# Optimization experiments

Hardware: AMD Instinct MI355X
Metric: run time of the kernel (lower is better)

## Reference

```python
import jax
import jax.numpy as jnp
from jax import lax

D_MODEL = 2048
BATCH = 1
SEQ = 8192
DEPTH = 2

EPS = 1e-6
Q_BLOCK = 128
NEG_INF = -1e30
FORCE = 1e9
NSA_HEADS = 16
NSA_GROUPS = 2
NSA_HPG = NSA_HEADS // NSA_GROUPS
NSA_DK = 64
NSA_DV = 64
NSA_CMP_HID = 64
CMP_LEN = 32
CMP_STRIDE = 16
SLC_LEN = 64
SLC_TOPK = 16
WINDOW = 512
MLA_HEADS = 8
Q_LORA = 512
KV_LORA = 512
QK_NOPE = 128
QK_ROPE = 64
V_HEAD = 128
ROPE_THETA = 10000.0
RWKV_HEAD = 64
RWKV_HEADS = D_MODEL // RWKV_HEAD
DECAY_LORA = 96
A_LORA = 96
LNX_EPS = 64e-5
NSA_Q_W = NSA_HEADS * NSA_DK
NSA_KV_W = 6 * NSA_GROUPS * NSA_DK
NSA_G_W = 3 * NSA_HEADS
NSA_Z_W = NSA_HEADS * NSA_DV
MLA_QA_W = Q_LORA
MLA_KVA_W = KV_LORA + QK_ROPE
MLA_Z_W = MLA_HEADS * V_HEAD
IN0_SIZES = (NSA_Q_W, NSA_KV_W, NSA_G_W, NSA_Z_W, MLA_QA_W, MLA_KVA_W, MLA_Z_W)
IN0_W = NSA_Q_W + NSA_KV_W + NSA_G_W + NSA_Z_W + MLA_QA_W + MLA_KVA_W + MLA_Z_W
MIX0_W = NSA_HEADS * NSA_DV + MLA_HEADS * V_HEAD


def rmsnorm(x, g):
    xf = x.astype(jnp.float32)
    y = xf * lax.rsqrt(jnp.mean(xf * xf, axis=-1, keepdims=True) + EPS)
    return (y * g.astype(jnp.float32)).astype(x.dtype)


def masked_softmax(s, mask, axis=-1):
    s = jnp.where(mask, s.astype(jnp.float32), NEG_INF)
    p = jax.nn.softmax(s, axis=axis)
    return jnp.where(mask, p, 0.0)


def alibi_slopes(n):
    return 2.0 ** (-8.0 * jnp.arange(1, n + 1, dtype=jnp.float32) / n)


def rope_angles(S, dim):
    inv = ROPE_THETA ** (-jnp.arange(0, dim, 2, dtype=jnp.float32) / dim)
    ang = jnp.arange(S, dtype=jnp.float32)[:, None] * inv[None]
    return jnp.cos(ang), jnp.sin(ang)


def apply_rope(x, cos, sin):
    x1, x2 = jnp.split(x.astype(jnp.float32), 2, axis=-1)
    extra = x.ndim - 3
    cos = cos.reshape(cos.shape[0], *([1] * extra), cos.shape[-1])
    sin = sin.reshape(sin.shape[0], *([1] * extra), sin.shape[-1])
    return jnp.concatenate([x1 * cos - x2 * sin, x1 * sin + x2 * cos], axis=-1).astype(x.dtype)


def split_cols(x, sizes):
    offs, acc = [], 0
    for s in sizes[:-1]:
        acc += s
        offs.append(acc)
    return jnp.split(x, offs, axis=-1)


def nsa_attention(q, kc, vc, ks, vs, kw, vw, gates,
                  pe_k, w1_k, b1_k, w2_k, pe_v, w1_v, b1_v, w2_v):
    B, S = q.shape[0], q.shape[1]
    G, HPG, DK = NSA_GROUPS, NSA_HPG, NSA_DK
    n_cmp = (S - CMP_LEN) // CMP_STRIDE + 1
    n_slc = S // SLC_LEN
    top = min(SLC_TOPK, n_slc)
    idx = jnp.arange(n_cmp)[:, None] * CMP_STRIDE + jnp.arange(CMP_LEN)[None]

    def compress(t, pe, w1, b1, w2):
        blk = t[:, idx] + pe[None, None, :, None, :]
        hid = jax.nn.silu(jnp.einsum('bnlgd,lde->bnge', blk, w1) + b1)
        return jnp.einsum('bnge,ed->bngd', hid, w2)

    k_cmp = compress(kc, pe_k, w1_k, b1_k, w2_k)
    v_cmp = compress(vc, pe_v, w1_v, b1_v, w2_v)
    cmp_start = jnp.arange(n_cmp) * CMP_STRIDE
    cmp_end = cmp_start + CMP_LEN - 1
    slc_start = jnp.arange(n_slc) * SLC_LEN
    overlap = ((cmp_start[:, None] < slc_start[None] + SLC_LEN)
               & (cmp_start[:, None] + CMP_LEN > slc_start[None])).astype(jnp.float32)
    ks_blk = ks.reshape(B, n_slc, SLC_LEN, G, DK).transpose(0, 3, 1, 2, 4)
    vs_blk = vs.reshape(B, n_slc, SLC_LEN, G, DK).transpose(0, 3, 1, 2, 4)
    pad = ((0, 0), (WINDOW, 0), (0, 0), (0, 0))
    kw_pad = jnp.pad(kw, pad)
    vw_pad = jnp.pad(vw, pad)
    slopes = alibi_slopes(NSA_HEADS).reshape(G, HPG)
    scale = DK ** -0.5
    qg = q.reshape(B, S, G, HPG, DK)
    gg = gates.reshape(B, S, G, HPG, 3)
    bidx = jnp.arange(B)[:, None, None, None]
    gidx = jnp.arange(G)[None, :, None, None]
    jb = jnp.arange(n_slc)

    def block(nb):
        start = nb * Q_BLOCK
        qb = lax.dynamic_slice_in_dim(qg, start, Q_BLOCK, axis=1)
        gb = lax.dynamic_slice_in_dim(gg, start, Q_BLOCK, axis=1)
        t = start + jnp.arange(Q_BLOCK)
        tf = t.astype(jnp.float32)
        s = jnp.einsum('bqghd,bngd->bghqn', qb, k_cmp).astype(jnp.float32) * scale
        s = s - slopes[None, :, :, None, None] * (tf[:, None] - cmp_end[None].astype(jnp.float32))
        p_cmp = masked_softmax(s, cmp_end[None] <= t[:, None])
        o_cmp = jnp.einsum('bghqn,bngd->bqghd', p_cmp.astype(v_cmp.dtype), v_cmp)
        imp = jnp.einsum('bghqn,nj->bgqj', p_cmp, overlap)
        cur = t // SLC_LEN
        forced = (jb[None] == 0) | (jb[None] == cur[:, None]) | (jb[None] == cur[:, None] - 1)
        imp = jnp.where(forced, FORCE, imp)
        imp = jnp.where(slc_start[None] <= t[:, None], imp, NEG_INF)
        _, sel = lax.top_k(imp, top)
        k_sel = ks_blk[bidx, gidx, sel]
        v_sel = vs_blk[bidx, gidx, sel]
        pos = sel[..., None] * SLC_LEN + jnp.arange(SLC_LEN)
        dist = t[None, None, :, None, None] - pos
        s = jnp.einsum('bqghd,bgqnld->bghqnl', qb, k_sel).astype(jnp.float32) * scale
        s = s - slopes[None, :, :, None, None, None] * dist[:, :, None].astype(jnp.float32)
        p = masked_softmax(s, (dist >= 0)[:, :, None], axis=(-2, -1))
        o_slc = jnp.einsum('bghqnl,bgqnld->bqghd', p.astype(v_sel.dtype), v_sel)
        kwb = lax.dynamic_slice_in_dim(kw_pad, start, WINDOW + Q_BLOCK, axis=1)
        vwb = lax.dynamic_slice_in_dim(vw_pad, start, WINDOW + Q_BLOCK, axis=1)
        spos = start - WINDOW + jnp.arange(WINDOW + Q_BLOCK)
        d = t[:, None] - spos[None]
        s = jnp.einsum('bqghd,bkgd->bghqk', qb, kwb).astype(jnp.float32) * scale
        s = s - slopes[None, :, :, None, None] * d.astype(jnp.float32)
        mw = (d >= 0) & (d < WINDOW) & (spos[None] >= 0)
        p = masked_softmax(s, mw)
        o_win = jnp.einsum('bghqk,bkgd->bqghd', p.astype(vwb.dtype), vwb)
        return gb[..., 0:1] * o_cmp + gb[..., 1:2] * o_slc + gb[..., 2:3] * o_win

    out = lax.map(block, jnp.arange(S // Q_BLOCK))
    return out.transpose(1, 0, 2, 3, 4, 5).reshape(B, S, NSA_HEADS * NSA_DV)


def mla_attention(q_a, kv_a, qa_g, w_qb, kva_g, w_kvb):
    B, S = q_a.shape[0], q_a.shape[1]
    q = (rmsnorm(q_a, qa_g) @ w_qb).reshape(B, S, MLA_HEADS, QK_NOPE + QK_ROPE)
    q_nope, q_pe = q[..., :QK_NOPE], q[..., QK_NOPE:]
    c_kv, k_pe = kv_a[..., :KV_LORA], kv_a[..., KV_LORA:]
    kv = (rmsnorm(c_kv, kva_g) @ w_kvb).reshape(B, S, MLA_HEADS, QK_NOPE + V_HEAD)
    k_nope, v = kv[..., :QK_NOPE], kv[..., QK_NOPE:]
    cos, sin = rope_angles(S, QK_ROPE)
    q_pe = apply_rope(q_pe, cos, sin)
    k_pe = apply_rope(k_pe, cos, sin)
    scale = (QK_NOPE + QK_ROPE) ** -0.5
    kpos = jnp.arange(S)

    def block(nb):
        start = nb * Q_BLOCK
        qn = lax.dynamic_slice_in_dim(q_nope, start, Q_BLOCK, axis=1)
        qp = lax.dynamic_slice_in_dim(q_pe, start, Q_BLOCK, axis=1)
        t = start + jnp.arange(Q_BLOCK)
        s = (jnp.einsum('bqhd,bkhd->bhqk', qn, k_nope)
             + jnp.einsum('bqhd,bkd->bhqk', qp, k_pe)).astype(jnp.float32) * scale
        p = masked_softmax(s, kpos[None] <= t[:, None])
        return jnp.einsum('bhqk,bkhd->bqhd', p.astype(v.dtype), v)

    out = lax.map(block, jnp.arange(S // Q_BLOCK))
    return out.transpose(1, 0, 2, 3, 4).reshape(B, S, MLA_HEADS * V_HEAD)


def hybrid_attention_mixer(h, w_in, w_out, pe_k, w1_k, b1_k, w2_k, pe_v, w1_v, b1_v, w2_v,
                           qa_g, w_qb, kva_g, w_kvb):
    B, S, _ = h.shape
    proj = h @ w_in
    nsa_q, nsa_kv, nsa_g, nsa_z, mla_qa, mla_kva, mla_z = split_cols(proj, IN0_SIZES)
    q = nsa_q.reshape(B, S, NSA_HEADS, NSA_DK)
    kv6 = nsa_kv.reshape(B, S, 6, NSA_GROUPS, NSA_DK)
    gates = jax.nn.sigmoid(nsa_g).reshape(B, S, NSA_HEADS, 3)
    o_nsa = nsa_attention(q, kv6[:, :, 0], kv6[:, :, 1], kv6[:, :, 2], kv6[:, :, 3],
                          kv6[:, :, 4], kv6[:, :, 5], gates,
                          pe_k, w1_k, b1_k, w2_k, pe_v, w1_v, b1_v, w2_v)
    o_mla = mla_attention(mla_qa, mla_kva, qa_g, w_qb, kva_g, w_kvb)
    y = jnp.concatenate([o_nsa * jax.nn.silu(nsa_z), o_mla * jax.nn.silu(mla_z)], axis=-1)
    return y @ w_out


def rwkv7_mixer(h, mu, w_r, w_k, w_v, w_z, w_o, w0, w1, w2, a0, a1, a2, k_k, k_a, r_k, lnx_g, lnx_b):
    B, S, D = h.shape
    H, N = RWKV_HEADS, RWKV_HEAD
    xx = jnp.pad(h, ((0, 0), (1, 0), (0, 0)))[:, :-1] - h
    xr, xw, xk, xv, xa, xz = [h + xx * mu[i] for i in range(6)]
    r = xr @ w_r
    k = xk @ w_k
    v = xv @ w_v
    z = xz @ w_z
    w = -jax.nn.softplus(-(w0 + jnp.tanh(xw @ w1) @ w2)) - 0.5
    decay = jnp.exp(-jnp.exp(w.astype(jnp.float32)))
    a = jax.nn.sigmoid(a0 + (xa @ a1) @ a2)

    def heads(t):
        return t.reshape(B, S, H, N).astype(jnp.float32)

    kk = heads(k * k_k)
    kk = kk / jnp.maximum(jnp.sqrt(jnp.sum(kk * kk, axis=-1, keepdims=True)), 1e-12)
    k = k * (1.0 + (a - 1.0) * k_a)
    r_h, k_h, v_h, a_h, w_h = heads(r), heads(k), heads(v), heads(a), heads(decay)

    def step(state, inp):
        r_t, w_t, k_t, v_t, kk_t, a_t = inp
        sa = jnp.einsum('bhvk,bhk->bhv', state, -kk_t)
        state = (state * w_t[:, :, None, :] + sa[..., None] * (kk_t * a_t)[:, :, None, :]
                 + v_t[..., None] * k_t[:, :, None, :])
        return state, jnp.einsum('bhvk,bhk->bhv', state, r_t)

    xs = tuple(t.transpose(1, 0, 2, 3) for t in (r_h, w_h, k_h, v_h, kk, a_h))
    s0 = jnp.zeros((B, H, N, N), jnp.float32)
    _, y = lax.scan(step, s0, xs)
    y = y.transpose(1, 0, 2, 3)
    mean = jnp.mean(y, axis=-1, keepdims=True)
    var = jnp.mean((y - mean) ** 2, axis=-1, keepdims=True)
    y = ((y - mean) * lax.rsqrt(var + LNX_EPS)).reshape(B, S, D) * lnx_g + lnx_b
    bonus = jnp.sum(r_h * k_h * r_k.reshape(H, N), axis=-1, keepdims=True) * v_h
    y = y + bonus.reshape(B, S, D)
    y = (y * jax.nn.silu(z.astype(jnp.float32))).astype(h.dtype)
    return y @ w_o


def setup_inputs(seed: int = 0) -> dict:
    key = jax.random.key(seed)
    keys = iter(jax.random.split(key, 64))
    D = D_MODEL
    E = (DEPTH + 1) // 2
    O = DEPTH // 2

    def nrm(shape, scale):
        return jax.random.normal(next(keys), shape, jnp.float32) * scale

    def uni(shape, lo, hi):
# ... rest of the reference not shown
```

## Files before the change

kernel.hip:

```cpp
#include <hip/hip_runtime.h>
#include <hip/hip_cooperative_groups.h>
#include <stdint.h>
#include <stdio.h>
namespace cg = cooperative_groups;

typedef unsigned short bf16_t;
using bf16x8 = __attribute__((ext_vector_type(8))) short;
using f32x4 = __attribute__((ext_vector_type(4))) float;

#ifndef PROBE
#define PROBE 0
#endif
#define S_ 8192
#define D_ 2048
#define NTHR 512

struct Params {
  const float* in[37];
  float* out;
  char* ws;
};
typedef const __attribute__((address_space(4))) Params* KP;

constexpr size_t MBy = 1u << 20;
// ... 887 lines not shown
          bf16_t* dst = km + ((size_t)hd * S_ + t) * 192 + 128;
          dst[ii] = o1; dst[32 + ii] = o2;
        }
      }
    }
  }
}

template <int DQK, int NCT>
__device__ __forceinline__ void qk_step(const bf16_t* __restrict__ Kb, int ldk, int kb, const bf16x8 (&qf)[DQK / 32][NCT],
                                        f32x4 (&s)[2][NCT], int r, int quad) {
#pragma unroll
  for (int sub = 0; sub < 2; sub++) {
    const bf16_t* kp = Kb + (size_t)(kb + sub * 16 + r) * ldk + quad * 8;
#pragma unroll
    for (int ct = 0; ct < NCT; ct++) s[sub][ct] = f32x4{0.f, 0.f, 0.f, 0.f};
#pragma unroll
    for (int ks = 0; ks < DQK / 32; ks++) {
      bf16x8 kf = *(const bf16x8*)(kp + ks * 32);
#pragma unroll
      for (int ct = 0; ct < NCT; ct++) s[sub][ct] = mfma_bf16(kf, qf[ks][ct], s[sub][ct]);
    }
  }
}

template <int DV, int NCT>
__device__ __forceinline__ void pv_step(const bf16_t* __restrict__ VT, size_t ldv, int kb, const bf16x8 (&pf)[NCT],
                                        f32x4 (&o)[DV / 16][NCT], int r, int quad) {
#pragma unroll
  for (int dt = 0; dt < DV / 16; dt++) {
    const bf16_t* vp = VT + (size_t)(dt * 16 + r) * ldv + kb + quad * 4;
    uint2 lo = *(const uint2*)vp;
    uint2 hi = *(const uint2*)(vp + 16);
    uint4 u = uint4{lo.x, lo.y, hi.x, hi.y};
    bf16x8 vf = *(bf16x8*)&u;
#pragma unroll
    for (int ct = 0; ct < NCT; ct++) o[dt][ct] = mfma_bf16(vf, pf[ct], o[dt][ct]);
  }
}

template <int DV>
__device__ __forceinline__ bf16x8 softmax_step(float (&sc)[8], unsigned vmask, float& m, float& l, f32x4 (&o)[DV / 16][1]) {
  return bf16x8{};
}

__device__ __forceinline__ float quad_max(float v) {
  v = fmaxf(v, __shfl_xor(v, 16));
  v = fmaxf(v, __shfl_xor(v, 32));
  return v;
}
__device__ __forceinline__ float quad_sum(float v) {
  v += __shfl_xor(v, 16);
  v += __shfl_xor(v, 32);
  return v;
}

#define SOFTMAX_UPDATE(DVT, NCTV, ct, sc, vm, mvar, lvar, oarr, pfout)                                   \
  {                                                                                                      \
    float mx_ = -1e30f;                                                                                  \
    _Pragma("unroll") for (int j_ = 0; j_ < 8; j_++) if ((vm >> j_) & 1) mx_ = fmaxf(mx_, sc[j_]);       \
    mx_ = quad_max(mx_);                                                                                 \
    const float mn_ = fmaxf(mvar, mx_);                                                                  \
    if (__ballot(mn_ > mvar) != 0ull) {                                                                  \
      const float al_ = __builtin_amdgcn_exp2f(mvar - mn_);                                              \
      lvar *= al_;                                                                                       \
      _Pragma("unroll") for (int dt_ = 0; dt_ < DVT / 16; dt_++) {                                       \
        oarr[dt_][ct][0] *= al_; oarr[dt_][ct][1] *= al_; oarr[dt_][ct][2] *= al_; oarr[dt_][ct][3] *= al_; \
      }                                                                                                  \
      mvar = mn_;                                                                                        \
    }                                                                                                    \
    float pp_[8];                                                                                        \
    float ls_ = 0.f;                                                                                     \
    _Pragma("unroll") for (int j_ = 0; j_ < 8; j_++) {                                                   \
      pp_[j_] = ((vm >> j_) & 1) ? __builtin_amdgcn_exp2f(sc[j_] - mn_) : 0.f;                           \
      ls_ += pp_[j_];                                                                                    \
    }                                                                                                    \
    lvar += ls_;                                                                                         \
    uint4 u_;                                                                                            \
    u_.x = pack2(pp_[0], pp_[1]); u_.y = pack2(pp_[2], pp_[3]);                                          \
    u_.z = pack2(pp_[4], pp_[5]); u_.w = pack2(pp_[6], pp_[7]);                                          \
    pfout = *(bf16x8*)&u_;                                                                               \
  }

struct KF { bf16x8 k[2][2]; };
struct VF { bf16x8 v[4]; };
__device__ __forceinline__ void load_kf(KF& f, const bf16_t* __restrict__ Kb, int kb, int r, int quad) {
#pragma unroll
  for (int sub = 0; sub < 2; sub++)
#pragma unroll
    for (int ks = 0; ks < 2; ks++) f.k[sub][ks] = *(const bf16x8*)(Kb + (size_t)(kb + sub * 16 + r) * 64 + ks * 32 + quad * 8);
}
__device__ __forceinline__ void load_vf(VF& f, const bf16_t* __restrict__ VT, size_t ldv, int kb, int r, int quad) {
  (void)ldv;
  const bf16_t* vb = VT + (size_t)(kb >> 5) * 2048 + r * 32 + quad * 4;
#pragma unroll
  for (int dt = 0; dt < 4; dt++) {
    const bf16_t* vp = vb + dt * 512;
    uint2 lo = *(const uint2*)vp;
    uint2 hi = *(const uint2*)(vp + 16);
    uint4 u = uint4{lo.x, lo.y, hi.x, hi.y};
    f.v[dt] = *(bf16x8*)&u;
  }
}
__device__ __forceinline__ void qk_from(const KF& f, const bf16x8 (&qf)[2][2], f32x4 (&s)[2][2]) {
#pragma unroll
  for (int sub = 0; sub < 2; sub++)
#pragma unroll
    for (int ct = 0; ct < 2; ct++) {
      s[sub][ct] = f32x4{0.f, 0.f, 0.f, 0.f};
#pragma unroll
      for (int ks = 0; ks < 2; ks++) s[sub][ct] = mfma_bf16(f.k[sub][ks], qf[ks][ct], s[sub][ct]);
    }
}
__device__ __forceinline__ void pv_from(const VF& f, const bf16x8 (&pf)[2], f32x4 (&o)[4][2]) {
#pragma unroll
  for (int dt = 0; dt < 4; dt++)
#pragma unroll
    for (int ct = 0; ct < 2; ct++) o[dt][ct] = mfma_bf16(f.v[dt], pf[ct], o[dt][ct]);
}

__device__ __forceinline__ void nsa_item(KP p, int g, int tile, float* wsm) {
  char* ws = p->ws;
  const int lane = get_tid() & 63, r = lane & 15, quad = lane >> 4;
  float* impc = wsm;
  float* vals = wsm + 2048;
  const bf16_t* qn = (const bf16_t*)(ws + O_QN);
  const bf16_t* kcmp = (const bf16_t*)(ws + O_KCMP) + (size_t)g * 512 * 64;
  const bf16_t* vcmpT = (const bf16_t*)(ws + O_VCMPT) + (size_t)g * 64 * 512;
  const bf16_t* ksb = (const bf16_t*)(ws + O_KS) + (size_t)g * S_ * 64;
  const bf16_t* kwb = (const bf16_t*)(ws + O_KW) + (size_t)g * S_ * 64;
  const bf16_t* vsT = (const bf16_t*)(ws + O_VST) + (size_t)g * 64 * S_;
  const bf16_t* vwT = (const bf16_t*)(ws + O_VWT) + (size_t)g * 64 * S_;
  const float* gates = (const float*)(ws + O_GATES);
  const int t0 = tile * 4;
  const int head = g * 8 + (r & 7);
  const float slope = exp2f(-0.5f * (float)(head + 1)) * 1.4426950408889634f;
  const float qs2 = 0.125f * 1.4426950408889634f;
  int tok[2];
  bf16x8 qf[2][2];
#pragma unroll
  for (int ct = 0; ct < 2; ct++) {
    tok[ct] = t0 + ct * 2 + (r >> 3);
#pragma unroll
    for (int ks = 0; ks < 2; ks++) qf[ks][ct] = *(const bf16x8*)(qn + (size_t)tok[ct] * 1024 + head * 64 + ks * 32 + quad * 8);
  }
  f32x4 oacc[4][2];
#pragma unroll
  for (int dt = 0; dt < 4; dt++)
#pragma unroll
    for (int ct = 0; ct < 2; ct++) oacc[dt][ct] = f32x4{0.f, 0.f, 0.f, 0.f};
  f32x4 o[4][2];
  float m[2], l[2];
  for (int i = lane; i < 2048; i += 64) impc[i] = 0.f;
  const int tlast = t0 + 3;
  if (tlast >= 31) {
    const int nmax = (tlast - 31) >> 4;
    const int nsteps = (nmax >> 5) + 1;
    const int lastkb = (nsteps - 1) * 32;
    m[0] = m[1] = -1e30f; l[0] = l[1] = 0.f;
    {
      KF kc_, kn_;
      load_kf(kc_, kcmp, 0, r, quad);
      for (int st = 0; st < nsteps; st++) {
        const int kb = st * 32;
        load_kf(kn_, kcmp, min(kb + 32, lastkb), r, quad);
        f32x4 s[2][2];
// ... 51 lines not shown
            int ce = n * 16 + 31;
            float sc = s[j >> 2][ct][j & 3] * qs2 - slope * (float)(tok[ct] - ce);
            pp[j] = (ce <= tok[ct]) ? __builtin_amdgcn_exp2f(sc - m[ct]) * il[ct] : 0.f;
            float hs = pp[j];
            hs += __shfl_xor(hs, 1);
            hs += __shfl_xor(hs, 2);
            hs += __shfl_xor(hs, 4);
            if ((r & 7) == 0) impc[(ct * 2 + (r >> 3)) * 512 + n] = hs;
          }
          uint4 u;
          u.x = pack2(pp[0], pp[1]); u.y = pack2(pp[2], pp[3]); u.z = pack2(pp[4], pp[5]); u.w = pack2(pp[6], pp[7]);
          pf[ct] = *(bf16x8*)&u;
        }
        pv_from(vc_, pf, o);
        kc_ = kn_;
        vc_ = vn_;
      }
    }
#pragma unroll
    for (int ct = 0; ct < 2; ct++) {
      float gt = gates[(size_t)tok[ct] * 48 + head * 3 + 0];
#pragma unroll
      for (int dt = 0; dt < 4; dt++)
#pragma unroll
        for (int i = 0; i < 4; i++) oacc[dt][ct][i] += gt * o[dt][ct][i];
    }
  }
  __builtin_amdgcn_s_waitcnt(0);
  __builtin_amdgcn_wave_barrier();
  unsigned long long mlo[4], mhi[4];
  const int cur = t0 >> 6;
#pragma unroll
  for (int tk = 0; tk < 4; tk++) {
    float va, vb;
    {
      int j = lane;
      float s5 = 0.f;
#pragma unroll
      for (int q = -1; q <= 3; q++) { int n = 4 * j + q; if (n >= 0) s5 += impc[tk * 512 + n]; }
      va = (j > cur) ? -1e30f : ((j == 0 || j == cur || j == cur - 1) ? 1e9f : s5);
      j = lane + 64;
      s5 = 0.f;
#pragma unroll
      for (int q = -1; q <= 3; q++) { int n = 4 * j + q; if (n < 512) s5 += impc[tk * 512 + n]; }
      vb = (j > cur) ? -1e30f : ((j == cur || j == cur - 1) ? 1e9f : s5);
    }
    __builtin_amdgcn_wave_barrier();
    vals[lane] = va;
    vals[lane + 64] = vb;
    __builtin_amdgcn_s_waitcnt(0);
    __builtin_amdgcn_wave_barrier();
    int ra_ = 0, rb_ = 0;
    for (int jj = 0; jj <= cur; jj += 4) {
      const float4 x4 = *(const float4*)(vals + jj);
      const float xs_[4] = {x4.x, x4.y, x4.z, x4.w};
#pragma unroll
      for (int e = 0; e < 4; e++) {
        const float x = xs_[e];
        ra_ += (x > va || (x == va && jj + e < lane)) ? 1 : 0;
        rb_ += (x > vb || (x == vb && jj + e < lane + 64)) ? 1 : 0;
      }
    }
    mlo[tk] = __ballot(ra_ < 16);
    mhi[tk] = __ballot(rb_ < 16);
    __builtin_amdgcn_wave_barrier();
  }
  unsigned long long mylo[2], myhi[2];
#pragma unroll
  for (int ct = 0; ct < 2; ct++) {
    int ti = ct * 2 + (r >> 3);
    mylo[ct] = (ti == 0) ? mlo[0] : (ti == 1) ? mlo[1] : (ti == 2) ? mlo[2] : mlo[3];
    myhi[ct] = (ti == 0) ? mhi[0] : (ti == 1) ? mhi[1] : (ti == 2) ? mhi[2] : mhi[3];
  }
  const unsigned long long ulo = mlo[0] | mlo[1] | mlo[2] | mlo[3];
  const unsigned long long uhi = mhi[0] | mhi[1] | mhi[2] | mhi[3];
  {
    m[0] = m[1] = -1e30f; l[0] = l[1] = 0.f;
#pragma unroll
    for (int dt = 0; dt < 4; dt++)
#pragma unroll
      for (int ct = 0; ct < 2; ct++) o[dt][ct] = f32x4{0.f, 0.f, 0.f, 0.f};
    const unsigned long long vlo = (cur >= 63) ? ~0ull : ((1ull << (cur + 1)) - 1ull);
    const unsigned long long vhi = (cur < 64) ? 0ull : ((cur - 64 >= 63) ? ~0ull : ((1ull << (cur - 63)) - 1ull));
    const unsigned long long wlo = ulo & vlo, whi = uhi & vhi;
    int kb = (wlo != 0ull) ? (__builtin_ctzll(wlo) * 64) : ((64 + __builtin_ctzll(whi | (1ull << 63))) * 64);
    KF kc_, kn_;
    VF vc_, vn_;
    load_kf(kc_, ksb, kb, r, quad);
    load_vf(vc_, vsT, S_, kb, r, quad);
    for (;;) {
      int nkb;
      if (!(kb & 32)) nkb = kb + 32;
      else {
        const int j = kb >> 6;
        int jn = -1;
        const unsigned long long mlo_ = (j < 63) ? (wlo >> (j + 1)) : 0ull;
        if (mlo_ != 0ull) jn = j + 1 + __builtin_ctzll(mlo_);
        else {
          const int jj = (j < 64) ? 0 : (j - 63);
          const unsigned long long mhi_ = (jj < 64) ? (whi >> jj) : 0ull;
          if (mhi_ != 0ull) jn = 64 + jj + __builtin_ctzll(mhi_);
        }
        nkb = (jn >= 0) ? jn * 64 : -1;
      }
      const int pkb = (nkb >= 0) ? nkb : kb;
      load_kf(kn_, ksb, pkb, r, quad);
      load_vf(vn_, vsT, S_, pkb, r, quad);
      {
        const int j = kb >> 6;
        f32x4 s[2][2];
        qk_from(kc_, qf, s);
        bf16x8 pf[2];
#pragma unroll
        for (int ct = 0; ct < 2; ct++) {
          const unsigned bit = (unsigned)(((j < 64) ? (mylo[ct] >> j) : (myhi[ct] >> (j - 64))) & 1ull);
          float sc[8];
          unsigned vm = 0;
#pragma unroll
          for (int q = 0; q < 8; q++) {
            int pos = kb + (q >> 2) * 16 + quad * 4 + (q & 3);
            sc[q] = s[q >> 2][ct][q & 3] * qs2 - slope * (float)(tok[ct] - pos);
            if (bit && pos <= tok[ct]) vm |= 1u << q;
          }
          SOFTMAX_UPDATE(64, 2, ct, sc, vm, m[ct], l[ct], o, pf[ct]);
        }
        pv_from(vc_, pf, o);
      }
      if (nkb < 0) break;
      kb = nkb;
      kc_ = kn_;
      vc_ = vn_;
    }
#pragma unroll
    for (int ct = 0; ct < 2; ct++) {
      float lt = quad_sum(l[ct]);
      float gt = gates[(size_t)tok[ct] * 48 + head * 3 + 1] * (lt > 0.f ? 1.f / lt : 0.f);
#pragma unroll
      for (int dt = 0; dt < 4; dt++)
#pragma unroll
        for (int i = 0; i < 4; i++) oacc[dt][ct][i] += gt * o[dt][ct][i];
    }
  }
  {
    m[0] = m[1] = -1e30f; l[0] = l[1] = 0.f;
#pragma unroll
    for (int dt = 0; dt < 4; dt++)
#pragma unroll
      for (int ct = 0; ct < 2; ct++) o[dt][ct] = f32x4{0.f, 0.f, 0.f, 0.f};
    int start = t0 - 511;
    if (start < 0) start = 0;
    start &= ~31;
    const int lastkb = tlast & ~31;
    KF kc_, kn_;
    VF vc_, vn_;
    load_kf(kc_, kwb, start, r, quad);
    load_vf(vc_, vwT, S_, start, r, quad);
    for (int kb = start; kb <= lastkb; kb += 32) {
      const int nkb = min(kb + 32, lastkb);
      load_kf(kn_, kwb, nkb, r, quad);
      load_vf(vn_, vwT, S_, nkb, r, quad);
      f32x4 s[2][2];
      qk_from(kc_, qf, s);
      bf16x8 pf[2];
#pragma unroll
      for (int ct = 0; ct < 2; ct++) {
        float sc[8];
        unsigned vm = 0;
#pragma unroll
        for (int q = 0; q < 8; q++) {
          int pos = kb + (q >> 2) * 16 + quad * 4 + (q & 3);
          int d = tok[ct] - pos;
          sc[q] = s[q >> 2][ct][q & 3] * qs2 - slope * (float)d;
          if (d >= 0 && d < 512) vm |= 1u << q;
        }
        SOFTMAX_UPDATE(64, 2, ct, sc, vm, m[ct], l[ct], o, pf[ct]);
      }
      pv_from(vc_, pf, o);
      kc_ = kn_;
      vc_ = vn_;
    }
#pragma unroll
    for (int ct = 0; ct < 2; ct++) {
      float lt = quad_sum(l[ct]);
      float gt = gates[(size_t)tok[ct] * 48 + head * 3 + 2] * (lt > 0.f ? 1.f / lt : 0.f);
#pragma unroll
      for (int dt = 0; dt < 4; dt++)
#pragma unroll
        for (int i = 0; i < 4; i++) oacc[dt][ct][i] += gt * o[dt][ct][i];
    }
  }
  const bf16_t* zn = (const bf16_t*)(ws + O_ZN);
  bf16_t* Y = (bf16_t*)(ws + O_Y);
#pragma unroll
  for (int ct = 0; ct < 2; ct++)
#pragma unroll
    for (int dt = 0; dt < 4; dt++) {
      int d = dt * 16 + quad * 4;
      uint2 zz = *(const uint2*)(zn + (size_t)tok[ct] * 1024 + head * 64 + d);
      float z0 = __uint_as_float(zz.x << 16), z1 = __uint_as_float(zz.x & 0xffff0000u);
      float z2 = __uint_as_float(zz.y << 16), z3 = __uint_as_float(zz.y & 0xffff0000u);
      uint2 ov;
      ov.x = pack2(oacc[dt][ct][0] * z0, oacc[dt][ct][1] * z1);
      ov.y = pack2(oacc[dt][ct][2] * z2, oacc[dt][ct][3] * z3);
      *(uint2*)(Y + (size_t)tok[ct] * 2048 + head * 64 + d) = ov;
    }
  __builtin_amdgcn_wave_barrier();
}

__device__ __forceinline__ void mla_block_item(KP p, int hd, int tile, char* smem) {
  char* ws = p->ws;
  const int tid = get_tid(), lane = tid & 63, wave = tid >> 6, r = lane & 15, quad = lane >> 4;
  const bf16_t* qm = (const bf16_t*)(ws + O_QM) + (size_t)hd * S_ * 192;
  const bf16_t* km = (const bf16_t*)(ws + O_KM) + (size_t)hd * S_ * 192;
  const bf16_t* vmT = (const bf16_t*)(ws + O_VMT) + (size_t)hd * 128 * S_;
// ... 463 lines not shown
          size_t o = sbase + row * 64 + colx;
          CHG[o] = f2bf(g_[x][v]);
          CHY[o] = f2bf(y1[x][v] + y2[x][v]);
          float gc = gC[row];
          CHP[o] = gc * (p_[x][v] + (row == colx ? 1.f : 0.f));
          CHQ[o] = gc * (q1[x][v] + q2[x][v]);
        }
      }
    }
    __syncthreads();
  }
}

__device__ __forceinline__ void phase10(KP p, int half, float* sm) {
  char* ws = p->ws;
  if (blockIdx.x >= 64) return;
  const int bidx = blockIdx.x;
  const int hl = bidx >> 2, vs = bidx & 3;
  const int tid = get_tid(), lane = tid & 63, wave = tid >> 6, r = lane & 15, q = lane >> 4;
  const float* CHP = (const float*)(ws + O_CHP);
  const float* CHQ = (const float*)(ws + O_CHQ);
  float* S0 = (float*)(ws + O_S0);
  float* Sb = sm;
  const size_t hbase = (size_t)(hl * 128) * 4096;
  if (wave < 4) {
    const float* Pb = CHP + hbase + (16 * wave + r) * 64 + 16 * q;
    const float* Qb = CHQ + hbase + (16 * wave + 4 * q) * 64 + vs * 16 + r;
    float4 A0, B0, C0, D0, A1, B1, C1, D1, A2, B2, C2, D2, A3, B3, C3, D3;
    f32x4 Q0, Q1, Q2, Q3;
#define PF_S(k_, c_)                                                         \
  {                                                                          \
    __builtin_amdgcn_sched_barrier(0);                                       \
    const size_t so_ = (size_t)min((c_), 127) * 4096;                        \
    A##k_ = *(const float4*)(Pb + so_);                                      \
    B##k_ = *(const float4*)(Pb + so_ + 4);                                  \
    C##k_ = *(const float4*)(Pb + so_ + 8);                                  \
    D##k_ = *(const float4*)(Pb + so_ + 12);                                 \
    Q##k_[0] = Qb[so_]; Q##k_[1] = Qb[so_ + 64]; Q##k_[2] = Qb[so_ + 128]; Q##k_[3] = Qb[so_ + 192]; \
    __builtin_amdgcn_sched_barrier(0);                                       \
  }
    f32x4 st = f32x4{0.f, 0.f, 0.f, 0.f};
#define STEP_S(k_, c_)                                                                         \
  {                                                                                            \
    float* sbuf = Sb + ((c_) & 1) * 16 * 68;                                                   \
    *(float4*)(sbuf + r * 68 + 16 * wave + 4 * q) = float4{st[0], st[1], st[2], st[3]};        \
    float a[16] = {A##k_.x, A##k_.y, A##k_.z, A##k_.w, B##k_.x, B##k_.y, B##k_.z, B##k_.w,      \
                   C##k_.x, C##k_.y, C##k_.z, C##k_.w, D##k_.x, D##k_.y, D##k_.z, D##k_.w};     \
    f32x4 acc = Q##k_;                                                                         \
    asm volatile("s_waitcnt lgkmcnt(0)\n\ts_barrier" ::: "memory");                            \
    f32x4 acc2 = f32x4{0.f, 0.f, 0.f, 0.f};                                                    \
    {                                                                                          \
      const float4 s0_ = *(const float4*)(sbuf + r * 68 + 16 * q), s1_ = *(const float4*)(sbuf + r * 68 + 16 * q + 4);  \
      const float4 s2_ = *(const float4*)(sbuf + r * 68 + 16 * q + 8), s3_ = *(const float4*)(sbuf + r * 68 + 16 * q + 12); \
      const float sv_[16] = {s0_.x, s0_.y, s0_.z, s0_.w, s1_.x, s1_.y, s1_.z, s1_.w, s2_.x, s2_.y, s2_.z, s2_.w, s3_.x, s3_.y, s3_.z, s3_.w}; \
      _Pragma("unroll") for (int ks = 0; ks < 16; ks += 2) {                                   \
        acc = __builtin_amdgcn_mfma_f32_16x16x4f32(a[ks], sv_[ks], acc, 0, 0, 0);              \
        acc2 = __builtin_amdgcn_mfma_f32_16x16x4f32(a[ks + 1], sv_[ks + 1], acc2, 0, 0, 0);    \
      }                                                                                        \
    }                                                                                          \
    PF_S(k_, (c_) + 4)                                                                         \
    _Pragma("unroll") for (int v = 0; v < 4; v++) acc[v] += acc2[v];                           \
    st = acc;                                                                                  \
  }
    PF_S(0, 0) PF_S(1, 1) PF_S(2, 2) PF_S(3, 3)
    for (int c = 0; c < 128; c += 4) {
      STEP_S(0, c) STEP_S(1, c + 1) STEP_S(2, c + 2) STEP_S(3, c + 3)
    }
  } else {
    const int w4 = wave - 4;
    for (int c = 0; c < 128; c++) {
      const float* sbuf = Sb + (c & 1) * 16 * 68;
      asm volatile("s_waitcnt lgkmcnt(0)\n\ts_barrier" ::: "memory");
      float* dst = S0 + hbase + (size_t)c * 4096 + vs * 16;
      const float4 sv4 = *(const float4*)(sbuf + r * 68 + 16 * w4 + 4 * q);
      const int k0_ = 16 * w4 + 4 * q;
      dst[(k0_ + 0) * 64 + r] = sv4.x; dst[(k0_ + 1) * 64 + r] = sv4.y; dst[(k0_ + 2) * 64 + r] = sv4.z; dst[(k0_ + 3) * 64 + r] = sv4.w;
    }
  }
}

__device__ __forceinline__ void phase10b(KP p, int half, float* sm) {
  char* ws = p->ws;
  constexpr int LS = 65;
  constexpr int TS = 64 * LS;
  float* S0s = sm;
  float* Ys = sm + 2 * TS;
  const int tid = get_tid(), lane = tid & 63, wave = tid >> 6, r = lane & 15, quad = lane >> 4;
  const float* S0 = (const float*)(ws + O_S0);
  const bf16_t* CHG = (const bf16_t*)(ws + O_CHG);
  const bf16_t* CHY = (const bf16_t*)(ws + O_CHY);
  const bf16_t* Vb = (const bf16_t*)(ws + O_V);
  const bf16_t* Zs = (const bf16_t*)(ws + O_ZS);
  const float* bon = (const float*)(ws + O_BON);
  const float* lg = p->in[35];
  const float* lb = p->in[36];
  bf16_t* YR = (bf16_t*)(ws + O_YR);
  const int it = wave >> 1, vt0 = (wave & 1) * 2;
  for (int s0 = blockIdx.x; s0 < 2048; s0 += 2 * (int)gridDim.x) {
    const int s1raw = s0 + (int)gridDim.x;
    const bool two = s1raw < 2048;
    const int slots[2] = {s0, two ? s1raw : s0};
    __syncthreads();
#pragma unroll
    for (int u = 0; u < 2; u++) {
      const size_t sbase = (size_t)slots[u] * 4096;
      for (int e = tid; e < 1024; e += NTHR) {
        const int k = e >> 4, v4 = (e & 15) * 4;
        const float4 f = *(const float4*)(S0 + sbase + k * 64 + v4);
        float* d_ = S0s + u * TS + k * LS + v4;
        d_[0] = f.x; d_[1] = f.y; d_[2] = f.z; d_[3] = f.w;
      }
    }
    float a[2][16];
    f32x4 acc[2][2];
#pragma unroll
    for (int u = 0; u < 2; u++) {
      const size_t sbase = (size_t)slots[u] * 4096;
      const bf16_t* G = CHG + sbase + (16 * it + r) * 64 + 16 * quad;
      unpack8(*(const uint4*)G, a[u]);
      unpack8(*(const uint4*)(G + 8), a[u] + 8);
#pragma unroll
      for (int v = 0; v < 4; v++) {
        acc[u][0][v] = bf2f(CHY[sbase + (16 * it + 4 * quad + v) * 64 + vt0 * 16 + r]);
        acc[u][1][v] = bf2f(CHY[sbase + (16 * it + 4 * quad + v) * 64 + vt0 * 16 + 16 + r]);
      }
    }
    __syncthreads();
#pragma unroll
    for (int ks = 0; ks < 16; ks++) {
#pragma unroll
      for (int u = 0; u < 2; u++) {
        const float* sp = S0s + u * TS + (16 * quad + ks) * LS + vt0 * 16 + r;
        acc[u][0] = __builtin_amdgcn_mfma_f32_16x16x4f32(a[u][ks], sp[0], acc[u][0], 0, 0, 0);
        acc[u][1] = __builtin_amdgcn_mfma_f32_16x16x4f32(a[u][ks], sp[16], acc[u][1], 0, 0, 0);
      }
    }
#pragma unroll
    for (int u = 0; u < 2; u++)
#pragma unroll
      for (int v = 0; v < 4; v++) {
        Ys[u * TS + (16 * it + 4 * quad + v) * LS + vt0 * 16 + r] = acc[u][0][v];
        Ys[u * TS + (16 * it + 4 * quad + v) * LS + vt0 * 16 + 16 + r] = acc[u][1][v];
      }
    __syncthreads();
#pragma unroll
    for (int u = 0; u < 2; u++) {
      if (u == 1 && !two) break;
      const int hl = slots[u] >> 7, c = slots[u] & 127, hd = half * 16 + hl;
      const int i = tid >> 3, vg = (tid & 7) * 8;
      const int t = c * 64 + i, ch = hd * 64 + vg;
      float y[8];
      float s = 0.f;
#pragma unroll
      for (int j = 0; j < 8; j++) { y[j] = Ys[u * TS + i * LS + vg + j]; s += y[j]; }
      s += __shfl_xor(s, 1); s += __shfl_xor(s, 2); s += __shfl_xor(s, 4);
      const float mean = s * (1.f / 64.f);
      float vr = 0.f;
#pragma unroll
      for (int j = 0; j < 8; j++) { float d = y[j] - mean; vr += d * d; }
      vr += __shfl_xor(vr, 1); vr += __shfl_xor(vr, 2); vr += __shfl_xor(vr, 4);
      const float rstd = rsqrtf(vr * (1.f / 64.f) + 64e-5f);
      const float bo = bon[(size_t)t * 32 + hd];
      const size_t gi = (size_t)t * 2048 + ch;
      float vv[8], zz[8];
      unpack8(*(const uint4*)(Vb + gi), vv);
      unpack8(*(const uint4*)(Zs + gi), zz);
      float o[8];
#pragma unroll
      for (int j = 0; j < 8; j++) o[j] = ((y[j] - mean) * rstd * lg[ch + j] + lb[ch + j] + bo * vv[j]) * zz[j];
      uint4 uu;
      uu.x = pack2(o[0], o[1]); uu.y = pack2(o[2], o[3]); uu.z = pack2(o[4], o[5]); uu.w = pack2(o[6], o[7]);
      *(uint4*)(YR + gi) = uu;
    }
  }
}

__device__ __forceinline__ void phase11(KP p) {
  char* ws = p->ws;
  const int lane = get_tid() & 63, wave = get_tid() >> 6;
  const bf16_t* yraw = (const bf16_t*)(ws + O_YRAW);
  const bf16_t* Vb = (const bf16_t*)(ws + O_V);
  const bf16_t* Zs = (const bf16_t*)(ws + O_ZS);
  const float* bon = (const float*)(ws + O_BON);
  const float* lg = p->in[35];
  const float* lb = p->in[36];
  bf16_t* YR = (bf16_t*)(ws + O_YR);
  for (int t = blockIdx.x * 8 + wave; t < S_; t += gridDim.x * 8) {
    const size_t base = (size_t)t * 2048 + lane * 32;
    float y[32];
#pragma unroll
    for (int x = 0; x < 4; x++) unpack8(*(const uint4*)(yraw + base + 8 * x), y + 8 * x);
    float s = 0.f;
#pragma unroll
    for (int x = 0; x < 32; x++) s += y[x];
    s += __shfl_xor(s, 1);
    float mean = s * (1.f / 64.f);
    float vr = 0.f;
#pragma unroll
    for (int x = 0; x < 32; x++) { float d = y[x] - mean; vr += d * d; }
    vr += __shfl_xor(vr, 1);
    float rstd = rsqrtf(vr * (1.f / 64.f) + 64e-5f);
    float bo = bon[(size_t)t * 32 + (lane >> 1)];
#pragma unroll
    for (int x = 0; x < 4; x++) {
      float vv[8], zz[8];
      unpack8(*(const uint4*)(Vb + base + 8 * x), vv);
      unpack8(*(const uint4*)(Zs + base + 8 * x), zz);
      float o[8];
#pragma unroll
      for (int j = 0; j < 8; j++) {
        int ch = lane * 32 + 8 * x + j;
        o[j] = ((y[8 * x + j] - mean) * rstd * lg[ch] + lb[ch] + bo * vv[j]) * zz[j];
      }
      uint4 u;
      u.x = pack2(o[0], o[1]); u.y = pack2(o[2], o[3]); u.z = pack2(o[4], o[5]); u.w = pack2(o[6], o[7]);
      *(uint4*)(YR + base + 8 * x) = u;
    }
  }
}

__device__ __forceinline__ void phase13(KP p) {
  const int lane = get_tid() & 63, wave = get_tid() >> 6;
  const float* g = p->in[5];
  for (int row = blockIdx.x * 8 + wave; row < S_; row += gridDim.x * 8) {
    float* xr = p->out + (size_t)row * 2048;
    float4 v[8];
    float ss = 0.f;
#pragma unroll
    for (int j = 0; j < 8; j++) {
      v[j] = *(const float4*)(xr + lane * 4 + 256 * j);
      ss += v[j].x * v[j].x + v[j].y * v[j].y + v[j].z * v[j].z + v[j].w * v[j].w;
    }
    ss = wave_sum(ss);
    float rstd = rsqrtf(ss * (1.f / 2048.f) + 1e-6f);
#pragma unroll
    for (int j = 0; j < 8; j++) {
      int col = lane * 4 + 256 * j;
      float4 gg = *(const float4*)(g + col);
      float4 o;
      o.x = v[j].x * rstd * gg.x; o.y = v[j].y * rstd * gg.y; o.z = v[j].z * rstd * gg.z; o.w = v[j].w * rstd * gg.w;
      *(float4*)(xr + col) = o;
    }
  }
}

#include <vector>

#define XB_TMO      128
#define XB_XCNT(j)  (256  + 64 * (j))
#define XB_XSUB(j)  (1280 + 64 * (j))
#define XB_XGEN(j)  (2304 + 64 * (j))
#define XB_TOP      3328
#define XB_TOPGEN   3392
#define XCD_BAR_WORDS 3456
#define XB_SPIN_CAP (1u << 18)
// ... 168 lines not shown
```

Before: 2.198 ms.

## Process full 64-key selected blocks per iteration and revert two-slot batching in phase10b

In the NSA selected-block branch, the software-pipelined 32-key loop with prefetch of the next block is replaced by a loop over set mask bits. Each iteration loads both 32-key halves of a 64-key block, computes both QK tiles, and runs a single 16-wide online-softmax update. This halves the number of max and rescale steps and removes the next-block search logic, but it drops the cross-iteration prefetch. Separately, phase10b goes back from handling two state slots per pass to one slot per pass, which shrinks shared memory and registers but adds more barrier-separated iterations.

```diff
diff --git a/kernel.hip b/kernel.hip
--- a/kernel.hip
+++ b/kernel.hip
@@ -993,6 +993,36 @@
     pfout = *(bf16x8*)&u_;                                                                               \
   }
 
+#define SOFTMAX_UPDATE16(DVT, ct, sc, vm, mvar, lvar, oarr, pfa, pfb)                                    \
+  {                                                                                                      \
+    float mx_ = -1e30f;                                                                                  \
+    _Pragma("unroll") for (int j_ = 0; j_ < 16; j_++) if ((vm >> j_) & 1) mx_ = fmaxf(mx_, sc[j_]);      \
+    mx_ = quad_max(mx_);                                                                                 \
+    const float mn_ = fmaxf(mvar, mx_);                                                                  \
+    if (__ballot(mn_ > mvar) != 0ull) {                                                                  \
+      const float al_ = __builtin_amdgcn_exp2f(mvar - mn_);                                              \
+      lvar *= al_;                                                                                       \
+      _Pragma("unroll") for (int dt_ = 0; dt_ < DVT / 16; dt_++) {                                       \
+        oarr[dt_][ct][0] *= al_; oarr[dt_][ct][1] *= al_; oarr[dt_][ct][2] *= al_; oarr[dt_][ct][3] *= al_; \
+      }                                                                                                  \
+      mvar = mn_;                                                                                        \
+    }                                                                                                    \
+    float pp_[16];                                                                                       \
+    float ls_ = 0.f;                                                                                     \
+    _Pragma("unroll") for (int j_ = 0; j_ < 16; j_++) {                                                  \
+      pp_[j_] = ((vm >> j_) & 1) ? __builtin_amdgcn_exp2f(sc[j_] - mn_) : 0.f;                           \
+      ls_ += pp_[j_];                                                                                    \
+    }                                                                                                    \
+    lvar += ls_;                                                                                         \
+    uint4 ua_, ub_;                                                                                      \
+    ua_.x = pack2(pp_[0], pp_[1]); ua_.y = pack2(pp_[2], pp_[3]);                                        \
+    ua_.z = pack2(pp_[4], pp_[5]); ua_.w = pack2(pp_[6], pp_[7]);                                        \
+    ub_.x = pack2(pp_[8], pp_[9]); ub_.y = pack2(pp_[10], pp_[11]);                                      \
+    ub_.z = pack2(pp_[12], pp_[13]); ub_.w = pack2(pp_[14], pp_[15]);                                    \
+    pfa = *(bf16x8*)&ua_;                                                                                \
+    pfb = *(bf16x8*)&ub_;                                                                                \
+  }
+
 struct KF { bf16x8 k[2][2]; };
 struct VF { bf16x8 v[4]; };
 __device__ __forceinline__ void load_kf(KF& f, const bf16_t* __restrict__ Kb, int kb, int r, int quad) {
@@ -1210,54 +1240,39 @@
       for (int ct = 0; ct < 2; ct++) o[dt][ct] = f32x4{0.f, 0.f, 0.f, 0.f};
     const unsigned long long vlo = (cur >= 63) ? ~0ull : ((1ull << (cur + 1)) - 1ull);
     const unsigned long long vhi = (cur < 64) ? 0ull : ((cur - 64 >= 63) ? ~0ull : ((1ull << (cur - 63)) - 1ull));
-    const unsigned long long wlo = ulo & vlo, whi = uhi & vhi;
-    int kb = (wlo != 0ull) ? (__builtin_ctzll(wlo) * 64) : ((64 + __builtin_ctzll(whi | (1ull << 63))) * 64);
-    KF kc_, kn_;
-    VF vc_, vn_;
-    load_kf(kc_, ksb, kb, r, quad);
-    load_vf(vc_, vsT, S_, kb, r, quad);
-    for (;;) {
-      int nkb;
-      if (!(kb & 32)) nkb = kb + 32;
-      else {
-        const int j = kb >> 6;
-        int jn = -1;
-        const unsigned long long mlo_ = (j < 63) ? (wlo >> (j + 1)) : 0ull;
-        if (mlo_ != 0ull) jn = j + 1 + __builtin_ctzll(mlo_);
-        else {
-          const int jj = (j < 64) ? 0 : (j - 63);
-          const unsigned long long mhi_ = (jj < 64) ? (whi >> jj) : 0ull;
-          if (mhi_ != 0ull) jn = 64 + jj + __builtin_ctzll(mhi_);
+    unsigned long long wlo = ulo & vlo, whi = uhi & vhi;
+    while ((wlo | whi) != 0ull) {
+      int j;
+      if (wlo != 0ull) { j = __builtin_ctzll(wlo); wlo &= wlo - 1ull; }
+      else { j = 64 + __builtin_ctzll(whi); whi &= whi - 1ull; }
+      const int kb = j * 64;
+      KF k0_, k1_;
+      VF v0_, v1_;
+      load_kf(k0_, ksb, kb, r, quad);
+      load_kf(k1_, ksb, kb + 32, r, quad);
+      load_vf(v0_, vsT, S_, kb, r, quad);
+      load_vf(v1_, vsT, S_, kb + 32, r, quad);
+      f32x4 s0[2][2], s1[2][2];
+      qk_from(k0_, qf, s0);
+      qk_from(k1_, qf, s1);
+      bf16x8 pfa[2], pfb[2];
+#pragma unroll
+      for (int ct = 0; ct < 2; ct++) {
+        const unsigned bit = (unsigned)(((j < 64) ? (mylo[ct] >> j) : (myhi[ct] >> (j - 64))) & 1ull);
+        float sc[16];
+        unsigned vm = 0;
+#pragma unroll
+        for (int q = 0; q < 8; q++) {
+          const int pos = kb + (q >> 2) * 16 + quad * 4 + (q & 3);
+          sc[q] = s0[q >> 2][ct][q & 3] * qs2 - slope * (float)(tok[ct] - pos);
+          sc[8 + q] = s1[q >> 2][ct][q & 3] * qs2 - slope * (float)(tok[ct] - pos - 32);
+          if (bit && pos <= tok[ct]) vm |= 1u << q;
+          if (bit && pos + 32 <= tok[ct]) vm |= 1u << (8 + q);
         }
-        nkb = (jn >= 0) ? jn * 64 : -1;
-      }
-      const int pkb = (nkb >= 0) ? nkb : kb;
-      load_kf(kn_, ksb, pkb, r, quad);
-      load_vf(vn_, vsT, S_, pkb, r, quad);
-      {
-        const int j = kb >> 6;
-        f32x4 s[2][2];
-        qk_from(kc_, qf, s);
-        bf16x8 pf[2];
-#pragma unroll
-        for (int ct = 0; ct < 2; ct++) {
-          const unsigned bit = (unsigned)(((j < 64) ? (mylo[ct] >> j) : (myhi[ct] >> (j - 64))) & 1ull);
-          float sc[8];
-          unsigned vm = 0;
-#pragma unroll
-          for (int q = 0; q < 8; q++) {
-            int pos = kb + (q >> 2) * 16 + quad * 4 + (q & 3);
-            sc[q] = s[q >> 2][ct][q & 3] * qs2 - slope * (float)(tok[ct] - pos);
-            if (bit && pos <= tok[ct]) vm |= 1u << q;
-          }
-          SOFTMAX_UPDATE(64, 2, ct, sc, vm, m[ct], l[ct], o, pf[ct]);
-        }
-        pv_from(vc_, pf, o);
-      }
-      if (nkb < 0) break;
-      kb = nkb;
-      kc_ = kn_;
-      vc_ = vn_;
+        SOFTMAX_UPDATE16(64, ct, sc, vm, m[ct], l[ct], o, pfa[ct], pfb[ct]);
+      }
+      pv_from(v0_, pfa, o);
+      pv_from(v1_, pfb, o);
     }
 #pragma unroll
     for (int ct = 0; ct < 2; ct++) {
@@ -1887,9 +1902,8 @@
 __device__ __forceinline__ void phase10b(KP p, int half, float* sm) {
   char* ws = p->ws;
   constexpr int LS = 65;
-  constexpr int TS = 64 * LS;
   float* S0s = sm;
-  float* Ys = sm + 2 * TS;
+  float* Ys = sm + 64 * LS;
   const int tid = get_tid(), lane = tid & 63, wave = tid >> 6, r = lane & 15, quad = lane >> 4;
   const float* S0 = (const float*)(ws + O_S0);
   const bf16_t* CHG = (const bf16_t*)(ws + O_CHG);
@@ -1900,64 +1914,47 @@
   const float* lg = p->in[35];
   const float* lb = p->in[36];
   bf16_t* YR = (bf16_t*)(ws + O_YR);
-  const int it = wave >> 1, vt0 = (wave & 1) * 2;
-  for (int s0 = blockIdx.x; s0 < 2048; s0 += 2 * (int)gridDim.x) {
-    const int s1raw = s0 + (int)gridDim.x;
-    const bool two = s1raw < 2048;
-    const int slots[2] = {s0, two ? s1raw : s0};
+  for (int slot = blockIdx.x; slot < 2048; slot += gridDim.x) {
+    const int hl = slot >> 7, c = slot & 127, hd = half * 16 + hl;
+    const size_t sbase = (size_t)slot * 4096;
     __syncthreads();
-#pragma unroll
-    for (int u = 0; u < 2; u++) {
-      const size_t sbase = (size_t)slots[u] * 4096;
-      for (int e = tid; e < 1024; e += NTHR) {
-        const int k = e >> 4, v4 = (e & 15) * 4;
-        const float4 f = *(const float4*)(S0 + sbase + k * 64 + v4);
-        float* d_ = S0s + u * TS + k * LS + v4;
-        d_[0] = f.x; d_[1] = f.y; d_[2] = f.z; d_[3] = f.w;
-      }
-    }
-    float a[2][16];
-    f32x4 acc[2][2];
-#pragma unroll
-    for (int u = 0; u < 2; u++) {
-      const size_t sbase = (size_t)slots[u] * 4096;
+    for (int e = tid; e < 1024; e += NTHR) {
+      const int k = e >> 4, v4 = (e & 15) * 4;
+      const float4 f = *(const float4*)(S0 + sbase + k * 64 + v4);
+      S0s[k * LS + v4] = f.x; S0s[k * LS + v4 + 1] = f.y; S0s[k * LS + v4 + 2] = f.z; S0s[k * LS + v4 + 3] = f.w;
+    }
+    const int it = wave >> 1, vt0 = (wave & 1) * 2;
+    float a[16];
+    {
       const bf16_t* G = CHG + sbase + (16 * it + r) * 64 + 16 * quad;
-      unpack8(*(const uint4*)G, a[u]);
-      unpack8(*(const uint4*)(G + 8), a[u] + 8);
-#pragma unroll
-      for (int v = 0; v < 4; v++) {
-        acc[u][0][v] = bf2f(CHY[sbase + (16 * it + 4 * quad + v) * 64 + vt0 * 16 + r]);
-        acc[u][1][v] = bf2f(CHY[sbase + (16 * it + 4 * quad + v) * 64 + vt0 * 16 + 16 + r]);
-      }
+      unpack8(*(const uint4*)G, a);
+      unpack8(*(const uint4*)(G + 8), a + 8);
+    }
+    f32x4 acc0, acc1;
+#pragma unroll
+    for (int v = 0; v < 4; v++) {
+      acc0[v] = bf2f(CHY[sbase + (16 * it + 4 * quad + v) * 64 + vt0 * 16 + r]);
+      acc1[v] = bf2f(CHY[sbase + (16 * it + 4 * quad + v) * 64 + vt0 * 16 + 16 + r]);
     }
     __syncthreads();
 #pragma unroll
     for (int ks = 0; ks < 16; ks++) {
-#pragma unroll
-      for (int u = 0; u < 2; u++) {
-        const float* sp = S0s + u * TS + (16 * quad + ks) * LS + vt0 * 16 + r;
-        acc[u][0] = __builtin_amdgcn_mfma_f32_16x16x4f32(a[u][ks], sp[0], acc[u][0], 0, 0, 0);
-        acc[u][1] = __builtin_amdgcn_mfma_f32_16x16x4f32(a[u][ks], sp[16], acc[u][1], 0, 0, 0);
-      }
-    }
-#pragma unroll
-    for (int u = 0; u < 2; u++)
-#pragma unroll
-      for (int v = 0; v < 4; v++) {
-        Ys[u * TS + (16 * it + 4 * quad + v) * LS + vt0 * 16 + r] = acc[u][0][v];
-        Ys[u * TS + (16 * it + 4 * quad + v) * LS + vt0 * 16 + 16 + r] = acc[u][1][v];
-      }
+      acc0 = __builtin_amdgcn_mfma_f32_16x16x4f32(a[ks], S0s[(16 * quad + ks) * LS + vt0 * 16 + r], acc0, 0, 0, 0);
+      acc1 = __builtin_amdgcn_mfma_f32_16x16x4f32(a[ks], S0s[(16 * quad + ks) * LS + vt0 * 16 + 16 + r], acc1, 0, 0, 0);
+    }
+#pragma unroll
+    for (int v = 0; v < 4; v++) {
+      Ys[(16 * it + 4 * quad + v) * LS + vt0 * 16 + r] = acc0[v];
+      Ys[(16 * it + 4 * quad + v) * LS + vt0 * 16 + 16 + r] = acc1[v];
+    }
     __syncthreads();
-#pragma unroll
-    for (int u = 0; u < 2; u++) {
-      if (u == 1 && !two) break;
-      const int hl = slots[u] >> 7, c = slots[u] & 127, hd = half * 16 + hl;
+    {
       const int i = tid >> 3, vg = (tid & 7) * 8;
       const int t = c * 64 + i, ch = hd * 64 + vg;
       float y[8];
       float s = 0.f;
 #pragma unroll
-      for (int j = 0; j < 8; j++) { y[j] = Ys[u * TS + i * LS + vg + j]; s += y[j]; }
+      for (int j = 0; j < 8; j++) { y[j] = Ys[i * LS + vg + j]; s += y[j]; }
       s += __shfl_xor(s, 1); s += __shfl_xor(s, 2); s += __shfl_xor(s, 4);
       const float mean = s * (1.f / 64.f);
       float vr = 0.f;
@@ -1973,9 +1970,9 @@
       float o[8];
 #pragma unroll
       for (int j = 0; j < 8; j++) o[j] = ((y[j] - mean) * rstd * lg[ch + j] + lb[ch + j] + bo * vv[j]) * zz[j];
-      uint4 uu;
-      uu.x = pack2(o[0], o[1]); uu.y = pack2(o[2], o[3]); uu.z = pack2(o[4], o[5]); uu.w = pack2(o[6], o[7]);
-      *(uint4*)(YR + gi) = uu;
+      uint4 u;
+      u.x = pack2(o[0], o[1]); u.y = pack2(o[2], o[3]); u.z = pack2(o[4], o[5]); u.w = pack2(o[6], o[7]);
+      *(uint4*)(YR + gi) = u;
     }
   }
 }
```

Result: no change. 2.196 ms (-0.1%).
